# Optimization experiments

Hardware: AMD Instinct MI355X
Metric: run time of the kernel (lower is better)

Reference implementation:

```python
import math
import jax
import jax.numpy as jnp
from jax import lax
import numpy as np

D_MODEL = 2048
BATCH = 4
SEQ = 2048
DEPTH = 2

CTX_LEN = 256
GRID_W = 64
EPS = 1e-6
N_BRANCH = 3

POOL_WINDOWS = (2, 4, 8, 16)
POOL_WIDTH = D_MODEL // 2
POOL_GROUP = POOL_WIDTH // len(POOL_WINDOWS)

DIFF_HEADS = 8
DIFF_HEAD_DIM = 64
DIFF_VDIM = 2 * DIFF_HEAD_DIM
DIFF_WIDTH = DIFF_HEADS * DIFF_VDIM
ROPE_THETA = 10000.0
Q_BLOCK = 128

GLA_HEADS = 4
GLA_DV = D_MODEL // 2 // GLA_HEADS
GLA_DK = GLA_DV // 2
GLA_KW = GLA_HEADS * GLA_DK
GLA_VW = GLA_HEADS * GLA_DV
GLA_RANK = 16
GLA_NORMALIZER = 16.0
GLA_CHUNK = 64

IN_SIZES = (POOL_WIDTH, POOL_WIDTH,
            DIFF_WIDTH, DIFF_WIDTH, DIFF_WIDTH, DIFF_WIDTH,
            GLA_KW, GLA_KW, GLA_VW, GLA_VW,
            GLA_RANK, GLA_RANK,
            N_BRANCH * D_MODEL)
D_IN = sum(IN_SIZES)


def split_in(z):
    idx = np.cumsum(IN_SIZES)[:-1].tolist()
    return jnp.split(z, idx, axis=-1)


def rms_norm(x, gain):
    xf = x.astype(jnp.float32)
    y = xf * lax.rsqrt(jnp.mean(xf * xf, axis=-1, keepdims=True) + EPS)
    return (y * gain.astype(jnp.float32)).astype(x.dtype)


def axial_rope(rows, cols):
    n_freq = DIFF_HEAD_DIM // 4
    inv = ROPE_THETA ** (-jnp.arange(n_freq, dtype=jnp.float32) / n_freq)
    ang = jnp.concatenate([rows.astype(jnp.float32)[:, None] * inv,
                           cols.astype(jnp.float32)[:, None] * inv], axis=-1)
    return jnp.cos(ang), jnp.sin(ang)


def apply_rope(t, cos, sin):
    half = DIFF_HEAD_DIM // 2
    tf = t.astype(jnp.float32)
    t1, t2 = tf[..., :half], tf[..., half:]
    cs = cos[None, :, None, None, :]
    sn = sin[None, :, None, None, :]
    return jnp.concatenate([t1 * cs - t2 * sn, t2 * cs + t1 * sn], axis=-1).astype(t.dtype)


def pool_mix(u, w_grp, scale):
    B, L, _ = u.shape
    uf = u.astype(jnp.float32)
    cs = jnp.concatenate([jnp.zeros_like(uf[:, :1]), jnp.cumsum(uf, axis=1)], axis=1)
    t = jnp.arange(L)
    groups = []
    for gi, w in enumerate(POOL_WINDOWS):
        sl = slice(gi * POOL_GROUP, (gi + 1) * POOL_GROUP)
        hi = jnp.clip(t + w // 2, 0, L)
        lo = jnp.clip(t - w // 2, 0, L)
        cnt = (hi - lo).astype(jnp.float32)[None, :, None]
        mean = (cs[:, hi, sl] - cs[:, lo, sl]) / cnt
        groups.append(mean - uf[:, :, sl])
    d = jnp.stack(groups, axis=2)
    y = jnp.einsum('blgc,gcd->blgd', d, w_grp.astype(jnp.float32)).reshape(B, L, POOL_WIDTH)
    return (y * scale.astype(jnp.float32)).astype(u.dtype)


def diff_attend(q, k, v, lam):
    s = jnp.einsum('bqhjd,bkhjd->bhjqk', q, k).astype(jnp.float32) * DIFF_HEAD_DIM ** -0.5
    p = jax.nn.softmax(s, axis=-1)
    a = p[:, :, 0] - lam * p[:, :, 1]
    return jnp.einsum('bhqk,bkhe->bqhe', a.astype(v.dtype), v)


def diff_post(o, subln, lambda_init):
    B, L = o.shape[:2]
    return (rms_norm(o, subln) * (1.0 - lambda_init)).reshape(B, L, DIFF_WIDTH)


def gla_log_decay(lr, w2, b):
    return jax.nn.log_sigmoid((lr @ w2 + b).astype(jnp.float32)) / GLA_NORMALIZER


def gla_chunk_scan(q, k, v, g, s0):
    B, L, H, _ = q.shape
    n = L // GLA_CHUNK
    C = GLA_CHUNK

    def chunks(t):
        return jnp.moveaxis(t.reshape(B, n, C, H, t.shape[-1]), 1, 0)

    lower = jnp.tril(jnp.ones((C, C), dtype=bool))[None, :, :, None, None]

    def step(s, inp):
        qc, kc, vc, gc = inp
        b = jnp.cumsum(gc, axis=1)
        o = jnp.einsum('bthk,bhkv->bthv', qc * jnp.exp(b), s)
        rel = jnp.exp(jnp.where(lower, b[:, :, None] - b[:, None], -jnp.inf))
        att = jnp.einsum('bthk,btshk,bshk->bhts', qc, rel, kc)
        o = o + jnp.einsum('bhts,bshv->bthv', att, vc)
        b_last = b[:, -1]
        s = s * jnp.exp(b_last)[..., None] + jnp.einsum(
            'bshk,bshv->bhkv', kc * jnp.exp(b_last[:, None] - b), vc)
        return s, o

    s, o = lax.scan(step, s0, (chunks(q), chunks(k), chunks(v), chunks(g)))
    return jnp.moveaxis(o, 0, 1).reshape(B, L, H, v.shape[-1]), s


def gla_final_state(k, v, g):
    b = jnp.cumsum(g, axis=1)
    return jnp.einsum('blhk,blhv->bhkv', k * jnp.exp(b[:, -1:] - b), v)


def gla_post(o, gain, gate):
    B, L = o.shape[:2]
    return rms_norm(o, gain).reshape(B, L, GLA_VW).astype(gate.dtype) * jax.nn.silu(gate)


def flip(t):
    return jnp.flip(t, axis=1)


def merge_branches(pool_o, diff_o, gla_o, mg, wbp, wbd, wbg, w_out):
    gp, gd, gg = jnp.split(jax.nn.sigmoid(mg), N_BRANCH, axis=-1)
    y = gp * (pool_o @ wbp) + gd * (diff_o @ wbd) + gg * (gla_o @ wbg)
    return y @ w_out


def hybrid_layer(x, ctx, c, c_ctx, cos, sin, norm_g, w_ada, b_ada, w_in, pool_w, pool_scale,
                 q_norm, k_norm, lam_q1, lam_k1, lam_q2, lam_k2, subln,
                 wgf, bgf, wgb, bgb, gla_norm, wbp, wbd, wbg, w_out,
                 lambda_init, need_ctx_out):
    B, L, _ = x.shape
    Lc = ctx.shape[1]
    shift, scale, gate = jnp.split(jax.nn.silu(c) @ w_ada + b_ada, 3, axis=-1)
    shift_c, scale_c, gate_c = jnp.split(jax.nn.silu(c_ctx) @ w_ada + b_ada, 3, axis=-1)
    h = rms_norm(x, norm_g) * (1.0 + scale[:, None]) + shift[:, None]
    hc = rms_norm(ctx, norm_g) * (1.0 + scale_c) + shift_c
    (pu, pg, dq, dk, dv, dg, gq, gk, gv, gg, glf, glb, mg) = split_in(h @ w_in)
    (pu_c, pg_c, dq_c, dk_c, dv_c, dg_c, gq_c, gk_c, gv_c, gg_c, glf_c, glb_c, mg_c) = split_in(hc @ w_in)

    pool_l = pool_mix(pu, pool_w, pool_scale) * jax.nn.silu(pg)

    def qk_heads(t, gain):
        return rms_norm(t.reshape(t.shape[0], t.shape[1], DIFF_HEADS, 2, DIFF_HEAD_DIM), gain)

    lam = (jnp.exp(jnp.sum(lam_q1.astype(jnp.float32) * lam_k1.astype(jnp.float32)))
           - jnp.exp(jnp.sum(lam_q2.astype(jnp.float32) * lam_k2.astype(jnp.float32)))
           + lambda_init)
    q_l = apply_rope(qk_heads(dq, q_norm), cos, sin)
    k_l = apply_rope(qk_heads(dk, k_norm), cos, sin)
    v_l = dv.reshape(B, L, DIFF_HEADS, DIFF_VDIM)
    k_c = qk_heads(dk_c, k_norm)
    v_c = dv_c.reshape(B, Lc, DIFF_HEADS, DIFF_VDIM)
    k_all = jnp.concatenate([k_c, k_l], axis=1)
    v_all = jnp.concatenate([v_c, v_l], axis=1)
    nb = L // Q_BLOCK
    qb = jnp.swapaxes(q_l.reshape(B, nb, Q_BLOCK, DIFF_HEADS, 2, DIFF_HEAD_DIM), 0, 1)
    o_l = lax.map(lambda qq: diff_attend(qq, k_all, v_all, lam), qb)
    o_l = jnp.swapaxes(o_l, 0, 1).reshape(B, L, DIFF_HEADS, DIFF_VDIM)
    diff_l = diff_post(o_l, subln, lambda_init) * jax.nn.silu(dg)

    def gla_inputs(tq, tk, tv, tlf, tlb):
        n = tq.shape[1]
        q_ = (tq.astype(jnp.float32) * GLA_DK ** -0.5).reshape(B, n, GLA_HEADS, GLA_DK)
        k_ = tk.astype(jnp.float32).reshape(B, n, GLA_HEADS, GLA_DK)
        v_ = tv.astype(jnp.float32).reshape(B, n, GLA_HEADS, GLA_DV)
        gf_ = gla_log_decay(tlf, wgf, bgf).reshape(B, n, GLA_HEADS, GLA_DK)
        gb_ = gla_log_decay(tlb, wgb, bgb).reshape(B, n, GLA_HEADS, GLA_DK)
        return q_, k_, v_, gf_, gb_

    ql, kl, vl, gfl, gbl = gla_inputs(gq, gk, gv, glf, glb)
    qc, kc, vc, gfc, gbc = gla_inputs(gq_c, gk_c, gv_c, glf_c, glb_c)
    s0 = jnp.zeros((B, GLA_HEADS, GLA_DK, GLA_DV), jnp.float32)
    if need_ctx_out:
        oc_f, s_f = gla_chunk_scan(qc, kc, vc, gfc, s0)
        oc_b, s_b = gla_chunk_scan(flip(qc), flip(kc), flip(vc), flip(gbc), s0)
        gla_c = gla_post(oc_f + flip(oc_b), gla_norm, gg_c)
    else:
        s_f = gla_final_state(kc, vc, gfc)
        s_b = gla_final_state(flip(kc), flip(vc), flip(gbc))
    ol_f, _ = gla_chunk_scan(ql, kl, vl, gfl, s_f)
    ol_b, _ = gla_chunk_scan(flip(ql), flip(kl), flip(vl), flip(gbl), s_b)
    gla_l = gla_post(ol_f + flip(ol_b), gla_norm, gg)

    x_new = x + gate[:, None] * merge_branches(pool_l, diff_l, gla_l, mg, wbp, wbd, wbg, w_out)
    if need_ctx_out:
        pool_c = pool_mix(pu_c, pool_w, pool_scale) * jax.nn.silu(pg_c)
        q_c = qk_heads(dq_c, q_norm)
        o_c = diff_attend(q_c, k_c, v_c, lam)
        diff_c = diff_post(o_c, subln, lambda_init) * jax.nn.silu(dg_c)
        ctx_new = ctx + gate_c * merge_branches(pool_c, diff_c, gla_c, mg_c, wbp, wbd, wbg, w_out)
    else:
        ctx_new = ctx
    return x_new, ctx_new


def setup_inputs(seed: int = 0) -> dict:
    key = jax.random.key(seed)
    ks = jax.random.split(key, 32)
    D = D_MODEL
    NL = DEPTH

    def nrm(k, shape, s):
        return jax.random.normal(k, shape, jnp.float32) * s

    return {
        "x": nrm(ks[0], (BATCH, SEQ, D), 1.0),
        "c": nrm(ks[1], (BATCH, D), 1.0),
        "ctx": nrm(ks[2], (BATCH, CTX_LEN, D), 1.0),
        "c_ctx": nrm(ks[3], (D,), 1.0),
        "norm_g": 1.0 + nrm(ks[4], (NL, D), 0.02),
        "w_ada": nrm(ks[5], (NL, D, 3 * D), 0.5 * D ** -0.5),
        "b_ada": nrm(ks[6], (NL, 3 * D), 0.01),
        "w_in": nrm(ks[7], (NL, D, D_IN), D ** -0.5),
        "pool_w": nrm(ks[8], (NL, len(POOL_WINDOWS), POOL_GROUP, POOL_GROUP), POOL_GROUP ** -0.5),
        "pool_scale": 1.0 + nrm(ks[9], (NL, POOL_WIDTH), 0.02),
        "diff_q_norm": 1.0 + nrm(ks[10], (NL, DIFF_HEAD_DIM), 0.02),
        "diff_k_norm": 1.0 + nrm(ks[11], (NL, DIFF_HEAD_DIM), 0.02),
        "diff_lam_q1": nrm(ks[12], (NL, DIFF_HEAD_DIM), 0.1),
        "diff_lam_k1": nrm(ks[13], (NL, DIFF_HEAD_DIM), 0.1),
        "diff_lam_q2": nrm(ks[14], (NL, DIFF_HEAD_DIM), 0.1),
        "diff_lam_k2": nrm(ks[15], (NL, DIFF_HEAD_DIM), 0.1),
        "diff_subln": 1.0 + nrm(ks[16], (NL, DIFF_VDIM), 0.02),
        "gla_w_gate_f": nrm(ks[17], (NL, GLA_RANK, GLA_KW), GLA_RANK ** -0.5),
        "gla_b_gate_f": nrm(ks[18], (NL, GLA_KW), 0.01),
        "gla_w_gate_b": nrm(ks[19], (NL, GLA_RANK, GLA_KW), GLA_RANK ** -0.5),
        "gla_b_gate_b": nrm(ks[20], (NL, GLA_KW), 0.01),
        "gla_norm": 1.0 + nrm(ks[21], (NL, GLA_DV), 0.02),
        "w_branch_pool": nrm(ks[22], (NL, POOL_WIDTH, D), POOL_WIDTH ** -0.5),
        "w_branch_diff": nrm(ks[23], (NL, DIFF_WIDTH, D), DIFF_WIDTH ** -0.5),
        "w_branch_gla": nrm(ks[24], (NL, GLA_VW, D), GLA_VW ** -0.5),
        "w_out": nrm(ks[25], (NL, D, D), D ** -0.5),
    }


def reference(x, c, ctx, c_ctx, norm_g, w_ada, b_ada, w_in, pool_w, pool_scale,
              diff_q_norm, diff_k_norm, diff_lam_q1, diff_lam_k1, diff_lam_q2, diff_lam_k2,
              diff_subln, gla_w_gate_f, gla_b_gate_f, gla_w_gate_b, gla_b_gate_b, gla_norm,
              w_branch_pool, w_branch_diff, w_branch_gla, w_out):
    L = x.shape[1]
# ... rest of the reference not shown
```

## Files before the change

kernel.hip:

```cpp
#include <hip/hip_runtime.h>
#include <hip/hip_cooperative_groups.h>
#include <cstdio>
#include <cstdint>
namespace cg = cooperative_groups;

#ifndef MK_N_LAUNCHES
#define MK_N_LAUNCHES 1
#endif

#define LAS __attribute__((address_space(3)))
typedef unsigned short bf16_t;
typedef short bf16x8 __attribute__((ext_vector_type(8)));
typedef float f32x4 __attribute__((ext_vector_type(4)));
typedef float f32x16 __attribute__((ext_vector_type(16)));
typedef unsigned u32x4 __attribute__((ext_vector_type(4)));
typedef unsigned u32x2 __attribute__((ext_vector_type(2)));

constexpr int DM = 2048, NB = 4, SEQ = 2048, LC = 256, ML = NB * SEQ, MC = NB * LC, MT = ML + MC;
constexpr int DIN = 15392, NZ = 15616;
constexpr int ZC_PU = 0, ZC_PG = 1024, ZC_DQ = 2048, ZC_DK = 3072, ZC_DV = 4096, ZC_DG = 5120, ZC_GQ = 6144, ZC_GK = 6656, ZC_GV = 7168, ZC_GG = 8192, ZC_LR = 9216, ZC_MG = 9472;
constexpr int LK = LC + SEQ;
constexpr float EPS = 1e-6f, LOG2E = 1.4426950408889634f;
constexpr int NPH = 15;

// ... 489 lines not shown
                    for (int e = 0; e < 4; ++e) { af += lf[e] * wf[4 * r4 + e]; ab += lb[e] * wb[4 * r4 + e]; } }
                gf[i].x = logsig_f(af.x) * (1.f / 16.f); gf[i].y = logsig_f(af.y) * (1.f / 16.f);
                gb[i].x = logsig_f(ab.x) * (1.f / 16.f); gb[i].y = logsig_f(ab.y) * (1.f / 16.f); sf += gf[i]; sb += gb[i]; }
            *(LAS f32x2v*)(segs + seg * 128 + 2 * cp) = sf; *(LAS f32x2v*)(segs + 1024 + seg * 128 + 2 * cp) = sb;
            __syncthreads();
            f32x2v pf = {0.f, 0.f}, pb = {0.f, 0.f}, totf = {0.f, 0.f}, totb = {0.f, 0.f};
#pragma unroll
            for (int s2 = 0; s2 < 8; ++s2) { const f32x2v vf = *(const LAS f32x2v*)(segs + s2 * 128 + 2 * cp), vb = *(const LAS f32x2v*)(segs + 1024 + s2 * 128 + 2 * cp);
                totf += vf; totb += vb; if (s2 < seg) { pf += vf; pb += vb; } }
            unsigned* gq0 = (unsigned*)(ws + OFF_GQ), *gq1 = (unsigned*)(ws + OFF_GQ + SZ_G);
            unsigned* gk0 = (unsigned*)(ws + OFF_GK), *gk1 = (unsigned*)(ws + OFF_GK + SZ_G);
            bf16_t* gh0 = (bf16_t*)(ws + OFF_GH), *gh1 = (bf16_t*)(ws + OFF_GH + SZ_G);
            f32x2v h0[8], h1[8];
#pragma unroll
            for (int i = 0; i < 8; ++i) { const int t = seg * 8 + i;
                pf += gf[i]; const f32x2v bs = totb - pb; pb += gb[i];
                const size_t row = rb + t;
                const unsigned qw = *(const unsigned*)(z + row * NZ + ZC_GQ + ch), kw = *(const unsigned*)(z + row * NZ + ZC_GK + ch);
                const float q0 = bflo(qw) * 0.08838834764831845f, q1 = bfhi(qw) * 0.08838834764831845f, k0 = bflo(kw), k1 = bfhi(kw);
                const size_t o = (row * 512 + ch) >> 1;
                gq0[o] = cvt_pk_bf16(q0 * __expf(pf.x), q1 * __expf(pf.y)); gk0[o] = cvt_pk_bf16(k0 * __expf(-pf.x), k1 * __expf(-pf.y));
                gq1[o] = cvt_pk_bf16(q0 * __expf(bs.x), q1 * __expf(bs.y)); gk1[o] = cvt_pk_bf16(k0 * __expf(-bs.x), k1 * __expf(-bs.y));
                h0[i].x = k0 * __expf(totf.x - pf.x); h0[i].y = k1 * __expf(totf.y - pf.y);
                h1[i].x = k0 * __expf(totb.x - bs.x); h1[i].y = k1 * __expf(totb.y - bs.y); }
            {
#pragma unroll
                for (int cc = 0; cc < 2; ++cc) { u32x4 w0, w1;
                    w0.x = cvt_pk_bf16(h0[0][cc], h0[1][cc]); w0.y = cvt_pk_bf16(h0[2][cc], h0[3][cc]); w0.z = cvt_pk_bf16(h0[4][cc], h0[5][cc]); w0.w = cvt_pk_bf16(h0[6][cc], h0[7][cc]);
                    w1.x = cvt_pk_bf16(h1[0][cc], h1[1][cc]); w1.y = cvt_pk_bf16(h1[2][cc], h1[3][cc]); w1.z = cvt_pk_bf16(h1[4][cc], h1[5][cc]); w1.w = cvt_pk_bf16(h1[6][cc], h1[7][cc]);
                    const size_t oh = ((size_t)c * 512 + ch + cc) * 64 + seg * 8;
                    *(u32x4*)(gh0 + oh) = w0; *(u32x4*)(gh1 + oh) = w1; } }
            if (seg == 0) { float* dec = (float*)(ws + OFF_DEC);
                *(f32x2v*)(dec + (size_t)c * 512 + ch) = (f32x2v){__expf(totf.x), __expf(totf.y)}; *(f32x2v*)(dec + (size_t)(144 + c) * 512 + ch) = (f32x2v){__expf(totb.x), __expf(totb.y)}; }
            __syncthreads();
        } else if (it < 864) {
            const int rb = 32 * (it - 576); if (!need_ctx && rb >= ML) continue;
            const int seq0 = rb < ML ? (rb / SEQ) * SEQ : ML + ((rb - ML) / LC) * LC; const int L = rb < ML ? SEQ : LC;
            const int ts = rb - seq0;
            bf16_t* dp = (bf16_t*)(ws + OFF_DPOOL); bf16_t* pgt = (bf16_t*)(ws + OFF_PGATE);
#pragma unroll
            for (int i = 0; i < 12; ++i) { const int idx = tid + 512 * i, rr = idx >> 7, c8 = (idx & 127) * 8, p = ts - 8 + rr;
                if (p >= 0 && p < L) *(LAS u32x4*)(lds + rr * 2048 + c8 * 2) = *(const u32x4*)(z + (size_t)(seq0 + p) * NZ + ZC_PU + c8); }
            __syncthreads();
            const int ch8 = 8 * (tid & 127), tg = tid >> 7, hw = 1 << (ch8 >> 8);
            const int tl0 = ts + 8 * tg;
            float psc[8];
            { const float* pp = inp(I_POOLS) + l * 1024 + ch8; const f32x4 p0 = *(const f32x4*)pp, p1 = *(const f32x4*)(pp + 4);
#pragma unroll
              for (int e = 0; e < 4; ++e) { psc[e] = p0[e]; psc[4 + e] = p1[e]; } }
            u32x4 pgw[8];
#pragma unroll
            for (int t = 0; t < 8; ++t) pgw[t] = *(const u32x4*)(z + (size_t)(seq0 + tl0 + t) * NZ + ZC_PG + ch8);
            const LAS unsigned char* lc = lds + ch8 * 2 - (ts - 8) * 2048;
            float sm[8] = {0.f, 0.f, 0.f, 0.f, 0.f, 0.f, 0.f, 0.f};
            { const int lo = max(tl0 - hw, 0), hi = min(tl0 + hw, L);
              for (int p = lo; p < hi; ++p) { float u[8]; unpack8(*(const LAS u32x4*)(lc + p * 2048), u);
#pragma unroll
                  for (int e = 0; e < 8; ++e) sm[e] += u[e]; } }
#pragma unroll
            for (int t = 0; t < 8; ++t) { const int tl = tl0 + t; const int lo = max(tl - hw, 0), hi = min(tl + hw, L);
                const float rc = __builtin_amdgcn_rcpf((float)(hi - lo));
                float cur[8], pgv[8], ua[8], ur[8];
                unpack8(*(const LAS u32x4*)(lc + tl * 2048), cur); unpack8(pgw[t], pgv);
                unpack8(*(const LAS u32x4*)(lc + min(tl + hw, L - 1) * 2048), ua); unpack8(*(const LAS u32x4*)(lc + max(tl - hw, 0) * 2048), ur);
                const float ma = (tl + hw < L) ? 1.f : 0.f, mr = (tl - hw >= 0) ? 1.f : 0.f;
                u32x4 wd, wg;
                wd.x = cvt_pk_bf16(sm[0] * rc - cur[0], sm[1] * rc - cur[1]); wd.y = cvt_pk_bf16(sm[2] * rc - cur[2], sm[3] * rc - cur[3]);
                wd.z = cvt_pk_bf16(sm[4] * rc - cur[4], sm[5] * rc - cur[5]); wd.w = cvt_pk_bf16(sm[6] * rc - cur[6], sm[7] * rc - cur[7]);
                wg.x = cvt_pk_bf16(psc[0] * silu_f(pgv[0]), psc[1] * silu_f(pgv[1])); wg.y = cvt_pk_bf16(psc[2] * silu_f(pgv[2]), psc[3] * silu_f(pgv[3]));
                wg.z = cvt_pk_bf16(psc[4] * silu_f(pgv[4]), psc[5] * silu_f(pgv[5])); wg.w = cvt_pk_bf16(psc[6] * silu_f(pgv[6]), psc[7] * silu_f(pgv[7]));
                const size_t o = (size_t)(seq0 + tl) * 1024 + ch8;
                *(u32x4*)(dp + o) = wd; *(u32x4*)(pgt + o) = wg;
#pragma unroll
                for (int e = 0; e < 8; ++e) sm[e] += ma * ua[e] - mr * ur[e]; }
            __syncthreads();
        } else {
            const int vi = it - 864, isg = vi >= 288, vj = isg ? vi - 288 : vi, c = vj >> 1, hv = vj & 1, rb = 64 * c;
            int b, key0; if (rb < ML) { b = rb >> 11; key0 = LC + (rb & 2047); } else { b = (rb - ML) >> 8; key0 = (rb - ML) & 255; }
            bf16_t* vT = (bf16_t*)(ws + OFF_VT); bf16_t* gvT = (bf16_t*)(ws + OFF_GVT);
#pragma unroll
            for (int i = 0; i < 8; ++i) { const int idx = tid + 512 * i, key = idx & 63, c8 = (idx >> 6) * 8;
                const u32x4 w = *(const u32x4*)(z + (size_t)(rb + key) * NZ + (isg ? ZC_GV : ZC_DV) + hv * 512 + c8);
                const unsigned ww[4] = {w.x, w.y, w.z, w.w}; const int pos = isg ? key : vt_pos(key);
#pragma unroll
                for (int e = 0; e < 8; ++e) *(LAS bf16_t*)(lds + (c8 + e) * 144 + pos * 2) = (bf16_t)((e & 1) ? (ww[e >> 1] >> 16) : (ww[e >> 1] & 0xffffu)); }
            __syncthreads();
#pragma unroll
            for (int i = 0; i < 8; ++i) { const int idx = tid + 512 * i, col = idx >> 3, k8 = idx & 7, colg = hv * 512 + col, h = colg >> 7, v = colg & 127;
                bf16_t* dst = isg ? gvT + ((size_t)c * 1024 + colg) * 64 + k8 * 8 : vT + ((size_t)(b * 8 + h) * 128 + v) * LK + key0 + k8 * 8;
                *(u32x4*)dst = *(const LAS u32x4*)(lds + col * 144 + k8 * 16); }
            __syncthreads();
        }
    }
    {
        const int gw = BID * 8 + wave, NGW = G * 8;
        bf16_t* qn = (bf16_t*)(ws + OFF_QN); bf16_t* qnc = (bf16_t*)(ws + OFF_QNC); bf16_t* kn = (bf16_t*)(ws + OFF_KN);
        for (int it = gw; it < MT * 2; it += NGW) {
            const int row = it >> 1, which = it & 1;
            const bool isctx = row >= ML; int b, t; if (!isctx) { b = row >> 11; t = row & 2047; } else { b = (row - ML) >> 8; t = (row - ML) & 255; }
            const bf16_t* zr = z + (size_t)row * NZ;
            {
                if (which == 0 && isctx && !need_ctx) continue;
                float x[16]; const bf16_t* src = zr + (which == 0 ? ZC_DQ : ZC_DK) + 16 * lane;
                unpack8(*(const u32x4*)src, x); unpack8(*(const u32x4*)(src + 8), x + 8);
                float ss = 0.f;
#pragma unroll
                for (int e = 0; e < 16; ++e) ss += x[e] * x[e];
                ss += __shfl_xor(ss, 1); ss += __shfl_xor(ss, 2);
                const float rstd = rsqrtf(ss * (1.f / 64.f) + EPS);
                const int m = lane & 3, sh = lane >> 2, h = sh >> 1, j = sh & 1;
                const float* gain = (which == 0 ? inp(I_QNORM) : inp(I_KNORM)) + l * 64 + 16 * m;
                float y[16];
#pragma unroll
                for (int e = 0; e < 16; ++e) y[e] = x[e] * rstd * gain[e];
                if (!isctx) {
                    const float posf = (float)((m & 1) ? (t & 63) : (t >> 6));
#pragma unroll
                    for (int e = 0; e < 16; ++e) { const float yp = __shfl_xor(y[e], 2);
                        const float ang = posf * exp2f(-(float)e * 0.8304820237218405f);
                        const float cs = __cosf(ang), sn = __sinf(ang);
                        y[e] = (m < 2) ? (y[e] * cs - yp * sn) : (y[e] * cs + yp * sn); }
                }
                bf16_t* dst;
                if (which == 0) {
#pragma unroll
                    for (int e = 0; e < 16; ++e) y[e] *= 0.125f * LOG2E;
                    dst = isctx ? qnc + (((size_t)(b * 8 + h) * 2 + j) * LC + t) * 64 + 16 * m : qn + (((size_t)(b * 8 + h) * 2 + j) * SEQ + t) * 64 + 16 * m;
                } else dst = kn + (((size_t)(b * 8 + h) * 2 + j) * LK + (isctx ? t : LC + t)) * 64 + 16 * m;
                u32x4 w0, w1;
                w0.x = cvt_pk_bf16(y[0], y[1]); w0.y = cvt_pk_bf16(y[2], y[3]); w0.z = cvt_pk_bf16(y[4], y[5]); w0.w = cvt_pk_bf16(y[6], y[7]);
                w1.x = cvt_pk_bf16(y[8], y[9]); w1.y = cvt_pk_bf16(y[10], y[11]); w1.z = cvt_pk_bf16(y[12], y[13]); w1.w = cvt_pk_bf16(y[14], y[15]);
                *(u32x4*)dst = w0; *(u32x4*)(dst + 8) = w1;
            }
        }
    }
}

constexpr int GL_Q = 0, GL_K = 17408, GL_KH = 34816, GL_VT = 53248, GL_ATT = 57856, GL_ST = 67072;
__device__ __forceinline__ void gla_unit(const Args& a, int l, LAS unsigned char* lds, int item) {
    const int tid = opaque_tid(), lane = tid & 63, w = __builtin_amdgcn_readfirstlane(tid >> 6);
    const int vs = item & 7, dir = (item >> 3) & 1, h = (item >> 4) & 3, b = item >> 6;
    const bool need_ctx = (l == 0);
    unsigned char* ws = opaque_ptr(a.ws);
    const bf16_t* z = (const bf16_t*)(ws + OFF_Z);
    const bf16_t* gq = (const bf16_t*)(ws + OFF_GQ + dir * SZ_G) + h * 128;
    const bf16_t* gk = (const bf16_t*)(ws + OFF_GK + dir * SZ_G) + h * 128;
    const bf16_t* gh = (const bf16_t*)(ws + OFF_GH + dir * SZ_G) + (size_t)h * 128 * 64;
    const float* dec = (const float*)(ws + OFF_DEC) + (size_t)dir * 144 * 512 + h * 128;
    bf16_t* od = (bf16_t*)(ws + OFF_OF + (size_t)dir * MT * 1024 * 2) + h * 256 + vs * 32;
    const bf16_t* gvt = (const bf16_t*)(ws + OFF_GVT) + (size_t)(h * 256 + vs * 32) * 64;
    const int fr = lane & 15, fq = lane >> 4;
    f32x4 sacc[2] = {(f32x4){0.f, 0.f, 0.f, 0.f}, (f32x4){0.f, 0.f, 0.f, 0.f}};
    for (int i = tid; i < 32 * 136 / 2; i += 512) ((LAS unsigned*)(lds + GL_ST))[i] = 0u;
    u32x4 rq[2], rk[2], rh[2], rv; float rdec;
    auto rowbase = [&](int s) -> int { if (s < 4) { const int ci = dir == 0 ? s : 3 - s; return ML + b * LC + 64 * ci; } const int ci = dir == 0 ? s - 4 : 35 - s; return b * SEQ + 64 * ci; };
#define GLA_LOAD(s) do { const int _rb = rowbase(s); _Pragma("unroll") for (int _i = 0; _i < 2; ++_i) { const int _idx = tid + 512 * _i, _r = _idx >> 4, _c = (_idx & 15) * 8; const size_t _o = (size_t)(_rb + _r) * 512 + _c; \
        rq[_i] = *(const u32x4*)(gq + _o); rk[_i] = *(const u32x4*)(gk + _o); rh[_i] = *(const u32x4*)(gh + ((size_t)(_rb >> 6) * 512 + (_idx >> 3)) * 64 + (_idx & 7) * 8); } \
        if (tid < 256) rv = *(const u32x4*)(gvt + ((size_t)(_rb >> 6) * 1024 + (tid >> 3)) * 64 + (tid & 7) * 8); \
        rdec = dec[(size_t)(_rb >> 6) * 512 + 16 * w + fr]; } while (0)
    GLA_LOAD(0);
    for (int s = 0; s < 36; ++s) {
        const int rb = rowbase(s);
        const float dk = rdec;
#pragma unroll
        for (int i = 0; i < 2; ++i) { const int idx = tid + 512 * i, r = idx >> 4, c = (idx & 15) * 8;
            *(LAS u32x4*)(lds + GL_Q + r * 272 + c * 2) = rq[i]; *(LAS u32x4*)(lds + GL_K + r * 272 + c * 2) = rk[i];
            *(LAS u32x4*)(lds + GL_KH + (idx >> 3) * 144 + (idx & 7) * 16) = rh[i]; }
        if (tid < 256) *(LAS u32x4*)(lds + GL_VT + (tid >> 3) * 144 + (tid & 7) * 16) = rv;
        __syncthreads();
        if (s + 1 < 36) GLA_LOAD(s + 1);
        {
            const int tt = w >> 1;
#pragma unroll
            for (int si = 0; si < 2; ++si) { const int st = 2 * (w & 1) + si; f32x4 acc = (f32x4){0.f, 0.f, 0.f, 0.f};
#pragma unroll
                for (int kk = 0; kk < 4; ++kk) { const bf16x8 af = *(const LAS bf16x8*)(lds + GL_Q + (16 * tt + fr) * 272 + (32 * kk + 8 * fq) * 2);
                    const bf16x8 bfr = *(const LAS bf16x8*)(lds + GL_K + (16 * st + fr) * 272 + (32 * kk + 8 * fq) * 2);
                    acc = __builtin_amdgcn_mfma_f32_16x16x32_bf16(af, bfr, acc, 0, 0, 0); }
#pragma unroll
                for (int j = 0; j < 4; ++j) { const int t = 16 * tt + 4 * fq + j, sc = 16 * st + fr; const bool keep = dir == 0 ? (sc <= t) : (sc >= t);
                    *(LAS bf16_t*)(lds + GL_ATT + t * 144 + sc * 2) = f2bf(keep ? acc[j] : 0.f); } }
        }
#pragma unroll
        for (int vt = 0; vt < 2; ++vt) { f32x4 acc = sacc[vt] * dk;
#pragma unroll
            for (int kk = 0; kk < 2; ++kk) { const bf16x8 af = *(const LAS bf16x8*)(lds + GL_VT + (16 * vt + fr) * 144 + (32 * kk + 8 * fq) * 2);
                const bf16x8 bfr = *(const LAS bf16x8*)(lds + GL_KH + (16 * w + fr) * 144 + (32 * kk + 8 * fq) * 2);
                acc = __builtin_amdgcn_mfma_f32_16x16x32_bf16(af, bfr, acc, 0, 0, 0); }
            sacc[vt] = acc; }
        __syncthreads();
        {
            const int tt = w >> 1, vt = w & 1; f32x4 acc = (f32x4){0.f, 0.f, 0.f, 0.f};
#pragma unroll
            for (int kk = 0; kk < 4; ++kk) { const bf16x8 af = *(const LAS bf16x8*)(lds + GL_Q + (16 * tt + fr) * 272 + (32 * kk + 8 * fq) * 2);
                const bf16x8 bfr = *(const LAS bf16x8*)(lds + GL_ST + (16 * vt + fr) * 272 + (32 * kk + 8 * fq) * 2);
                acc = __builtin_amdgcn_mfma_f32_16x16x32_bf16(af, bfr, acc, 0, 0, 0); }
#pragma unroll
            for (int kk = 0; kk < 2; ++kk) { const bf16x8 af = *(const LAS bf16x8*)(lds + GL_ATT + (16 * tt + fr) * 144 + (32 * kk + 8 * fq) * 2);
                const bf16x8 bfr = *(const LAS bf16x8*)(lds + GL_VT + (16 * vt + fr) * 144 + (32 * kk + 8 * fq) * 2);
                acc = __builtin_amdgcn_mfma_f32_16x16x32_bf16(af, bfr, acc, 0, 0, 0); }
            if (s >= 4 || need_ctx) {
#pragma unroll
                for (int j = 0; j < 4; ++j) od[(size_t)(rb + 16 * tt + 4 * fq + j) * 1024 + 16 * vt + fr] = f2bf(acc[j]); }
        }
        __syncthreads();
#pragma unroll
        for (int vt = 0; vt < 2; ++vt)
#pragma unroll
            for (int j = 0; j < 4; ++j) *(LAS bf16_t*)(lds + GL_ST + (16 * vt + 4 * fq + j) * 272 + (16 * w + fr) * 2) = f2bf(sacc[vt][j]);
    }
    __syncthreads();
#undef GLA_LOAD
}

constexpr int AT_BUF = 36864, AT_K = 0, AT_V = 18432;
template <bool SHIFT>
__device__ __forceinline__ void attn_unit(LAS unsigned char* lds, const bf16_t* qbase, int Lq, int q0, const bf16_t* kbase, const bf16_t* vtbase, int nkeys,
                                          float c2, float lam, float post_scale, const float* subln, const bf16_t* dg, bf16_t* outp, int row0) {
    const int tid = opaque_tid(), lane = tid & 63, w = __builtin_amdgcn_readfirstlane(tid >> 6), q32 = lane & 31, hi = lane >> 5;
    const int j = w >> 2, qg = w & 3;
    bf16x8 qf[4];
#pragma unroll
    for (int kk = 0; kk < 4; ++kk) qf[kk] = *(const bf16x8*)(qbase + ((size_t)j * Lq + q0 + 32 * qg + q32) * 64 + 16 * kk + 8 * hi);
    f32x16 o[4];
#pragma unroll
    for (int vt = 0; vt < 4; ++vt)
#pragma unroll
        for (int r = 0; r < 16; ++r) o[vt][r] = 0.f;
    float lsum = 0.f;
    const int nt = nkeys >> 6;
    u32x4 skA[2], svA[2];
#define AT_LOAD(sk, sv, i) do { _Pragma("unroll") for (int _c = 0; _c < 2; ++_c) { const int _idx = tid + 512 * _c; \
        sk[_c] = *(const u32x4*)(kbase + ((size_t)(_idx >> 9) * LK + 64 * (i) + ((_idx & 511) >> 3)) * 64 + (_idx & 7) * 8); \
        sv[_c] = *(const u32x4*)(vtbase + (size_t)(_idx >> 3) * LK + 64 * (i) + (_idx & 7) * 8); } } while (0)
#define AT_STORE(sk, sv, p) do { _Pragma("unroll") for (int _c = 0; _c < 2; ++_c) { const int _idx = tid + 512 * _c; \
        *(LAS u32x4*)(lds + (p) * AT_BUF + AT_K + ((_idx >> 9) * 64 + ((_idx & 511) >> 3)) * 144 + (_idx & 7) * 16) = sk[_c]; \
        *(LAS u32x4*)(lds + (p) * AT_BUF + AT_V + (_idx >> 3) * 144 + (_idx & 7) * 16) = sv[_c]; } } while (0)
#define AT_KF(kb, kk) (*(const LAS bf16x8*)(Kb + (32 * (kb) + q32) * 144 + (16 * (kk) + 8 * hi) * 2))
#define AT_VF(ks, vt) (*(const LAS bf16x8*)(Vb + (32 * (vt) + q32) * 144 + (16 * (ks) + 8 * hi) * 2))
#define AT_TILE(p) do { \
        LAS unsigned char* Kb = lds + (p) * AT_BUF + AT_K + j * (64 * 144); LAS unsigned char* Vb = lds + (p) * AT_BUF + AT_V; \
        bf16x8 kf[4], vf[4], vg[4]; \
        _Pragma("unroll") for (int kk = 0; kk < 4; ++kk) kf[kk] = AT_KF(0, kk); \
        _Pragma("unroll") for (int kb = 0; kb < 2; ++kb) { \
            _Pragma("unroll") for (int vt = 0; vt < 4; ++vt) vf[vt] = AT_VF(2 * kb, vt); \
            __builtin_amdgcn_sched_barrier(0); \
            f32x16 s; \
            _Pragma("unroll") for (int r = 0; r < 16; ++r) s[r] = 0.f; \
            _Pragma("unroll") for (int kk = 0; kk < 4; ++kk) s = __builtin_amdgcn_mfma_f32_32x32x16_bf16(kf[kk], qf[kk], s, 0, 0, 0); \
            __builtin_amdgcn_sched_barrier(0); \
            _Pragma("unroll") for (int vt = 0; vt < 4; ++vt) vg[vt] = AT_VF(2 * kb + 1, vt); \
            if (kb == 0) { _Pragma("unroll") for (int kk = 0; kk < 4; ++kk) kf[kk] = AT_KF(1, kk); } \
            __builtin_amdgcn_sched_barrier(0); \
            _Pragma("unroll") for (int r = 0; r < 16; ++r) { s[r] = __builtin_amdgcn_exp2f(SHIFT ? s[r] - c2 : s[r]); lsum += s[r]; } \
            u32x4 pw0, pw1; \
            pw0.x = cvt_pk_bf16(s[0], s[1]); pw0.y = cvt_pk_bf16(s[2], s[3]); pw0.z = cvt_pk_bf16(s[4], s[5]); pw0.w = cvt_pk_bf16(s[6], s[7]); \
            pw1.x = cvt_pk_bf16(s[8], s[9]); pw1.y = cvt_pk_bf16(s[10], s[11]); pw1.z = cvt_pk_bf16(s[12], s[13]); pw1.w = cvt_pk_bf16(s[14], s[15]); \
            const bf16x8 pb0 = __builtin_bit_cast(bf16x8, pw0), pb1 = __builtin_bit_cast(bf16x8, pw1); \
            _Pragma("unroll") for (int vt = 0; vt < 4; ++vt) o[vt] = __builtin_amdgcn_mfma_f32_32x32x16_bf16(vf[vt], pb0, o[vt], 0, 0, 0); \
            _Pragma("unroll") for (int vt = 0; vt < 4; ++vt) o[vt] = __builtin_amdgcn_mfma_f32_32x32x16_bf16(vg[vt], pb1, o[vt], 0, 0, 0); \
            __builtin_amdgcn_sched_barrier(0); \
        } } while (0)
    AT_LOAD(skA, svA, 0); AT_STORE(skA, svA, 0);
    __syncthreads();
    for (int i = 0; i < nt; i += 2) {
        AT_LOAD(skA, svA, i + 1);
        AT_TILE(0);
        AT_STORE(skA, svA, 1);
        __syncthreads();
        if (i + 2 < nt) AT_LOAD(skA, svA, i + 2);
        AT_TILE(1);
        if (i + 2 < nt) AT_STORE(skA, svA, 0);
        __syncthreads();
    }
#undef AT_TILE
#undef AT_KF
#undef AT_VF
#undef AT_LOAD
#undef AT_STORE
    lsum += __shfl_xor(lsum, 32);
    LAS float* xch = (LAS float*)lds + (size_t)qg * 4096 + lane;
    if (j == 1) {
        const float sc = lam / lsum;
#pragma unroll
        for (int vt = 0; vt < 4; ++vt)
#pragma unroll
            for (int r = 0; r < 16; ++r) xch[(vt * 16 + r) * 64] = o[vt][r] * sc;
    }
    __syncthreads();
    if (j == 0) {
        const float i0 = 1.f / lsum;
        float ss = 0.f;
#pragma unroll
        for (int vt = 0; vt < 4; ++vt)
#pragma unroll
            for (int r = 0; r < 16; ++r) { const float v = o[vt][r] * i0 - xch[(vt * 16 + r) * 64]; o[vt][r] = v; ss += v * v; }
        ss += __shfl_xor(ss, 32);
        const float rstd = rsqrtf(ss * (1.f / 128.f) + EPS) * post_scale;
        const size_t row = (size_t)row0 + 32 * qg + q32;
#pragma unroll
        for (int vt = 0; vt < 4; ++vt)
#pragma unroll
            for (int g4 = 0; g4 < 4; ++g4) {
                const int v0 = 32 * vt + 8 * g4 + 4 * hi;
                const u32x2 gz = *(const u32x2*)(dg + row * NZ + v0);
                const f32x4 sl = *(const f32x4*)(subln + v0);
                const float r0 = o[vt][4 * g4 + 0] * rstd * sl[0] * silu_f(bflo(gz.x)), r1 = o[vt][4 * g4 + 1] * rstd * sl[1] * silu_f(bfhi(gz.x));
                const float r2 = o[vt][4 * g4 + 2] * rstd * sl[2] * silu_f(bflo(gz.y)), r3 = o[vt][4 * g4 + 3] * rstd * sl[3] * silu_f(bfhi(gz.y));
                u32x2 wv; wv.x = cvt_pk_bf16(r0, r1); wv.y = cvt_pk_bf16(r2, r3);
                *(u32x2*)(outp + row * 1024 + v0) = wv;
            }
    }
    __syncthreads();
}

__device__ __forceinline__ void phase_mix(const Args& a, int l, LAS unsigned char* lds) {
    const int G = opaque_s(gridDim.x);
    unsigned char* ws = opaque_ptr(a.ws);
    const bool need_ctx = (l == 0);
#ifndef NO_GLA
    for (int it = BID; it < 256; it += G) gla_unit(a, l, lds, ((it & 7) * 4 + (it >> 6)) * 8 + ((it >> 3) & 7));
#if defined(REPEAT_SUB) && REPEAT_SUB == 1
    for (int it = BID; it < 256; it += G) gla_unit(a, l, lds, it);
#endif
#endif
#ifndef NO_ATT
    {
        const float* scal = (const float*)(ws + OFF_SCAL) + l * 4;
        const float lam = scal[0], c2 = scal[1], post = 1.f - scal[2];
        const bf16_t* z = (const bf16_t*)(ws + OFF_Z);
        const int nun = 512 + (need_ctx ? 64 : 0);
        const bool big = c2 > 48.f;
#define ATTN_UNIT(...) do { if (big) attn_unit<true>(__VA_ARGS__); else attn_unit<false>(__VA_ARGS__); } while (0)
#if defined(REPEAT_SUB) && REPEAT_SUB == 2
        for (int rep = 0; rep < 2; ++rep)
#endif
        for (int u = BID; u < nun; u += G) {
            if (u < 512) { const int vc = (u & 7) * 64 + (u >> 3), bh = vc >> 4, qb = vc & 15, b = bh >> 3, h = bh & 7;
                ATTN_UNIT(lds, (const bf16_t*)(ws + OFF_QN) + (size_t)bh * 2 * SEQ * 64, SEQ, 128 * qb, (const bf16_t*)(ws + OFF_KN) + (size_t)bh * 2 * LK * 64,
                          (const bf16_t*)(ws + OFF_VT) + (size_t)bh * 128 * LK, LK, c2, lam, post, inp(I_SUBLN) + l * 128, z + ZC_DG + h * 128, (bf16_t*)(ws + OFF_DIFFO) + h * 128, b * SEQ + 128 * qb);
            } else { const int uu = u - 512, bh = uu >> 1, qb = uu & 1, b = bh >> 3, h = bh & 7;
                ATTN_UNIT(lds, (const bf16_t*)(ws + OFF_QNC) + (size_t)bh * 2 * LC * 64, LC, 128 * qb, (const bf16_t*)(ws + OFF_KN) + (size_t)bh * 2 * LK * 64,
                          (const bf16_t*)(ws + OFF_VT) + (size_t)bh * 128 * LK, LC, c2, lam, post, inp(I_SUBLN) + l * 128, z + ZC_DG + h * 128, (bf16_t*)(ws + OFF_DIFFO) + h * 128, ML + b * LC + 128 * qb);
            }
        }
    }
#endif
#ifndef NO_POOL
    {
        const int Mrows = need_ctx ? MT : ML;
        pg8::Gemm g{(const bf16_t*)(ws + OFF_DPOOL), (const bf16_t*)(ws + OFF_POOLT + (size_t)l * SZ_POOLT), Mrows, 1024, 256, 1024, 256, 256};
        pg8::StaticOrder S; S.init(Mrows, 1024, G, BID);
        pg8::EpiPool E{(bf16_t*)(ws + OFF_POOLO), (const bf16_t*)(ws + OFF_PGATE)};
        pg8::gemm_phase<pg8::EpiPool, pg8::StaticOrder, true, true>(lds, g, S, E);
    }
#endif
}

__device__ __forceinline__ void phase_post(const Args& a, int l) {
    const int tid = opaque_tid(), lane = tid & 63, wave = tid >> 6, G = opaque_s(gridDim.x);
    const int gw = BID * 8 + wave, NGW = G * 8;
    unsigned char* ws = opaque_ptr(a.ws);
    const bf16_t* z = (const bf16_t*)(ws + OFF_Z);
    const bf16_t* of = (const bf16_t*)(ws + OFF_OF); const bf16_t* ob = of + (size_t)MT * 1024;
    bf16_t* go = (bf16_t*)(ws + OFF_GLAO);
// ... 176 lines not shown
```

Baseline: 2.401 ms.

## Keep GLA intra-chunk scores in registers and double-buffer chunk prefetch

Reworks the chunked GLA loop. Each wave now computes the transposed masked Q·K^T tile for its query rows and packs it straight into MFMA B-operand registers, so the P·V product is fused with the state product and the LDS round-trip and one barrier per chunk go away. KH and VT tiles are written to LDS with a permuted column order so the register-packed scores line up with the MFMA reduction layout. Loads are prefetched two chunks ahead using two register sets, and outputs are written as packed bf16 pairs. The cost is higher register pressure, which could lower occupancy, and a more intricate layout permutation that must stay consistent.

```diff
diff --git a/kernel.hip b/kernel.hip
--- a/kernel.hip
+++ b/kernel.hip
@@ -665,65 +665,130 @@
     const int fr = lane & 15, fq = lane >> 4;
     f32x4 sacc[2] = {(f32x4){0.f, 0.f, 0.f, 0.f}, (f32x4){0.f, 0.f, 0.f, 0.f}};
     for (int i = tid; i < 32 * 136 / 2; i += 512) ((LAS unsigned*)(lds + GL_ST))[i] = 0u;
-    u32x4 rq[2], rk[2], rh[2], rv; float rdec;
+    u32x4 rqA[2], rkA[2], rhA[2], rvA, rqB[2], rkB[2], rhB[2], rvB; float rdecA, rdecB;
     auto rowbase = [&](int s) -> int { if (s < 4) { const int ci = dir == 0 ? s : 3 - s; return ML + b * LC + 64 * ci; } const int ci = dir == 0 ? s - 4 : 35 - s; return b * SEQ + 64 * ci; };
-#define GLA_LOAD(s) do { const int _rb = rowbase(s); _Pragma("unroll") for (int _i = 0; _i < 2; ++_i) { const int _idx = tid + 512 * _i, _r = _idx >> 4, _c = (_idx & 15) * 8; const size_t _o = (size_t)(_rb + _r) * 512 + _c; \
-        rq[_i] = *(const u32x4*)(gq + _o); rk[_i] = *(const u32x4*)(gk + _o); rh[_i] = *(const u32x4*)(gh + ((size_t)(_rb >> 6) * 512 + (_idx >> 3)) * 64 + (_idx & 7) * 8); } \
-        if (tid < 256) rv = *(const u32x4*)(gvt + ((size_t)(_rb >> 6) * 1024 + (tid >> 3)) * 64 + (tid & 7) * 8); \
-        rdec = dec[(size_t)(_rb >> 6) * 512 + 16 * w + fr]; } while (0)
-    GLA_LOAD(0);
-    for (int s = 0; s < 36; ++s) {
+#define GLA_LOADA(s) do { const int _rb = rowbase(s); _Pragma("unroll") for (int _i = 0; _i < 2; ++_i) { const int _idx = tid + 512 * _i, _r = _idx >> 4, _c = (_idx & 15) * 8; const size_t _o = (size_t)(_rb + _r) * 512 + _c; \
+        rqA[_i] = *(const u32x4*)(gq + _o); rkA[_i] = *(const u32x4*)(gk + _o); rhA[_i] = *(const u32x4*)(gh + ((size_t)(_rb >> 6) * 512 + (_idx >> 3)) * 64 + (_idx & 7) * 8); } \
+        if (tid < 256) rvA = *(const u32x4*)(gvt + ((size_t)(_rb >> 6) * 1024 + (tid >> 3)) * 64 + (tid & 7) * 8); \
+        rdecA = dec[(size_t)(_rb >> 6) * 512 + 16 * w + fr]; } while (0)
+#define GLA_LOADB(s) do { const int _rb = rowbase(s); _Pragma("unroll") for (int _i = 0; _i < 2; ++_i) { const int _idx = tid + 512 * _i, _r = _idx >> 4, _c = (_idx & 15) * 8; const size_t _o = (size_t)(_rb + _r) * 512 + _c; \
+        rqB[_i] = *(const u32x4*)(gq + _o); rkB[_i] = *(const u32x4*)(gk + _o); rhB[_i] = *(const u32x4*)(gh + ((size_t)(_rb >> 6) * 512 + (_idx >> 3)) * 64 + (_idx & 7) * 8); } \
+        if (tid < 256) rvB = *(const u32x4*)(gvt + ((size_t)(_rb >> 6) * 1024 + (tid >> 3)) * 64 + (tid & 7) * 8); \
+        rdecB = dec[(size_t)(_rb >> 6) * 512 + 16 * w + fr]; } while (0)
+    GLA_LOADA(0); GLA_LOADB(1);
+    for (int s0_ = 0; s0_ < 36; s0_ += 2) {
+      { const int s = s0_;
         const int rb = rowbase(s);
-        const float dk = rdec;
+        const float dk = rdecA;
 #pragma unroll
         for (int i = 0; i < 2; ++i) { const int idx = tid + 512 * i, r = idx >> 4, c = (idx & 15) * 8;
-            *(LAS u32x4*)(lds + GL_Q + r * 272 + c * 2) = rq[i]; *(LAS u32x4*)(lds + GL_K + r * 272 + c * 2) = rk[i];
-            *(LAS u32x4*)(lds + GL_KH + (idx >> 3) * 144 + (idx & 7) * 16) = rh[i]; }
-        if (tid < 256) *(LAS u32x4*)(lds + GL_VT + (tid >> 3) * 144 + (tid & 7) * 16) = rv;
+            *(LAS u32x4*)(lds + GL_Q + r * 272 + c * 2) = rqA[i]; *(LAS u32x4*)(lds + GL_K + r * 272 + c * 2) = rkA[i];
+            const int s0 = (idx & 7) * 8, p1 = (s0 & 32) + 8 * ((s0 & 15) >> 2) + 4 * ((s0 >> 4) & 1);
+            *(LAS u32x2*)(lds + GL_KH + (idx >> 3) * 144 + p1 * 2) = (u32x2){rhA[i].x, rhA[i].y}; *(LAS u32x2*)(lds + GL_KH + (idx >> 3) * 144 + (p1 + 8) * 2) = (u32x2){rhA[i].z, rhA[i].w}; }
+        if (tid < 256) { const int s0 = (tid & 7) * 8, p1 = (s0 & 32) + 8 * ((s0 & 15) >> 2) + 4 * ((s0 >> 4) & 1);
+            *(LAS u32x2*)(lds + GL_VT + (tid >> 3) * 144 + p1 * 2) = (u32x2){rvA.x, rvA.y}; *(LAS u32x2*)(lds + GL_VT + (tid >> 3) * 144 + (p1 + 8) * 2) = (u32x2){rvA.z, rvA.w}; }
         __syncthreads();
-        if (s + 1 < 36) GLA_LOAD(s + 1);
+        if (s + 2 < 36) GLA_LOADA(s + 2);
+        const int tt = w >> 1, vt = w & 1;
+        bf16x8 pb[2];
         {
-            const int tt = w >> 1;
-#pragma unroll
-            for (int si = 0; si < 2; ++si) { const int st = 2 * (w & 1) + si; f32x4 acc = (f32x4){0.f, 0.f, 0.f, 0.f};
-#pragma unroll
-                for (int kk = 0; kk < 4; ++kk) { const bf16x8 af = *(const LAS bf16x8*)(lds + GL_Q + (16 * tt + fr) * 272 + (32 * kk + 8 * fq) * 2);
-                    const bf16x8 bfr = *(const LAS bf16x8*)(lds + GL_K + (16 * st + fr) * 272 + (32 * kk + 8 * fq) * 2);
+            f32x4 at[4];
+#pragma unroll
+            for (int st = 0; st < 4; ++st) { f32x4 acc = (f32x4){0.f, 0.f, 0.f, 0.f};
+#pragma unroll
+                for (int kk = 0; kk < 4; ++kk) { const bf16x8 af = *(const LAS bf16x8*)(lds + GL_K + (16 * st + fr) * 272 + (32 * kk + 8 * fq) * 2);
+                    const bf16x8 bfr = *(const LAS bf16x8*)(lds + GL_Q + (16 * tt + fr) * 272 + (32 * kk + 8 * fq) * 2);
                     acc = __builtin_amdgcn_mfma_f32_16x16x32_bf16(af, bfr, acc, 0, 0, 0); }
 #pragma unroll
-                for (int j = 0; j < 4; ++j) { const int t = 16 * tt + 4 * fq + j, sc = 16 * st + fr; const bool keep = dir == 0 ? (sc <= t) : (sc >= t);
-                    *(LAS bf16_t*)(lds + GL_ATT + t * 144 + sc * 2) = f2bf(keep ? acc[j] : 0.f); } }
+                for (int j = 0; j < 4; ++j) { const int sc = 16 * st + 4 * fq + j, t = 16 * tt + fr; const bool keep = dir == 0 ? (sc <= t) : (sc >= t); acc[j] = keep ? acc[j] : 0.f; }
+                at[st] = acc; }
+#pragma unroll
+            for (int p = 0; p < 2; ++p) { u32x4 pw; pw.x = cvt_pk_bf16(at[2 * p][0], at[2 * p][1]); pw.y = cvt_pk_bf16(at[2 * p][2], at[2 * p][3]);
+                pw.z = cvt_pk_bf16(at[2 * p + 1][0], at[2 * p + 1][1]); pw.w = cvt_pk_bf16(at[2 * p + 1][2], at[2 * p + 1][3]); pb[p] = __builtin_bit_cast(bf16x8, pw); }
         }
-#pragma unroll
-        for (int vt = 0; vt < 2; ++vt) { f32x4 acc = sacc[vt] * dk;
-#pragma unroll
-            for (int kk = 0; kk < 2; ++kk) { const bf16x8 af = *(const LAS bf16x8*)(lds + GL_VT + (16 * vt + fr) * 144 + (32 * kk + 8 * fq) * 2);
+        {
+            f32x4 acc = (f32x4){0.f, 0.f, 0.f, 0.f};
+#pragma unroll
+            for (int kk = 0; kk < 4; ++kk) { const bf16x8 af = *(const LAS bf16x8*)(lds + GL_ST + (16 * vt + fr) * 272 + (32 * kk + 8 * fq) * 2);
+                const bf16x8 bfr = *(const LAS bf16x8*)(lds + GL_Q + (16 * tt + fr) * 272 + (32 * kk + 8 * fq) * 2);
+                acc = __builtin_amdgcn_mfma_f32_16x16x32_bf16(af, bfr, acc, 0, 0, 0); }
+#pragma unroll
+            for (int p = 0; p < 2; ++p) { const bf16x8 af = *(const LAS bf16x8*)(lds + GL_VT + (16 * vt + fr) * 144 + (32 * p + 8 * fq) * 2);
+                acc = __builtin_amdgcn_mfma_f32_16x16x32_bf16(af, pb[p], acc, 0, 0, 0); }
+            if (s >= 4 || need_ctx) { u32x2 wv; wv.x = cvt_pk_bf16(acc[0], acc[1]); wv.y = cvt_pk_bf16(acc[2], acc[3]);
+                *(u32x2*)(od + (size_t)(rb + 16 * tt + fr) * 1024 + 16 * vt + 4 * fq) = wv; }
+        }
+#pragma unroll
+        for (int vt2 = 0; vt2 < 2; ++vt2) { f32x4 acc = sacc[vt2] * dk;
+#pragma unroll
+            for (int kk = 0; kk < 2; ++kk) { const bf16x8 af = *(const LAS bf16x8*)(lds + GL_VT + (16 * vt2 + fr) * 144 + (32 * kk + 8 * fq) * 2);
                 const bf16x8 bfr = *(const LAS bf16x8*)(lds + GL_KH + (16 * w + fr) * 144 + (32 * kk + 8 * fq) * 2);
                 acc = __builtin_amdgcn_mfma_f32_16x16x32_bf16(af, bfr, acc, 0, 0, 0); }
-            sacc[vt] = acc; }
+            sacc[vt2] = acc; }
         __syncthreads();
+#pragma unroll
+        for (int vt = 0; vt < 2; ++vt)
+#pragma unroll
+            for (int j = 0; j < 4; ++j) *(LAS bf16_t*)(lds + GL_ST + (16 * vt + 4 * fq + j) * 272 + (16 * w + fr) * 2) = f2bf(sacc[vt][j]);
+      }
+      { const int s = s0_ + 1;
+        const int rb = rowbase(s);
+        const float dk = rdecB;
+#pragma unroll
+        for (int i = 0; i < 2; ++i) { const int idx = tid + 512 * i, r = idx >> 4, c = (idx & 15) * 8;
+            *(LAS u32x4*)(lds + GL_Q + r * 272 + c * 2) = rqB[i]; *(LAS u32x4*)(lds + GL_K + r * 272 + c * 2) = rkB[i];
+            const int s0 = (idx & 7) * 8, p1 = (s0 & 32) + 8 * ((s0 & 15) >> 2) + 4 * ((s0 >> 4) & 1);
+            *(LAS u32x2*)(lds + GL_KH + (idx >> 3) * 144 + p1 * 2) = (u32x2){rhB[i].x, rhB[i].y}; *(LAS u32x2*)(lds + GL_KH + (idx >> 3) * 144 + (p1 + 8) * 2) = (u32x2){rhB[i].z, rhB[i].w}; }
+        if (tid < 256) { const int s0 = (tid & 7) * 8, p1 = (s0 & 32) + 8 * ((s0 & 15) >> 2) + 4 * ((s0 >> 4) & 1);
+            *(LAS u32x2*)(lds + GL_VT + (tid >> 3) * 144 + p1 * 2) = (u32x2){rvB.x, rvB.y}; *(LAS u32x2*)(lds + GL_VT + (tid >> 3) * 144 + (p1 + 8) * 2) = (u32x2){rvB.z, rvB.w}; }
+        __syncthreads();
+        if (s + 2 < 36) GLA_LOADB(s + 2);
+        const int tt = w >> 1, vt = w & 1;
+        bf16x8 pb[2];
         {
-            const int tt = w >> 1, vt = w & 1; f32x4 acc = (f32x4){0.f, 0.f, 0.f, 0.f};
-#pragma unroll
-            for (int kk = 0; kk < 4; ++kk) { const bf16x8 af = *(const LAS bf16x8*)(lds + GL_Q + (16 * tt + fr) * 272 + (32 * kk + 8 * fq) * 2);
-                const bf16x8 bfr = *(const LAS bf16x8*)(lds + GL_ST + (16 * vt + fr) * 272 + (32 * kk + 8 * fq) * 2);
+            f32x4 at[4];
+#pragma unroll
+            for (int st = 0; st < 4; ++st) { f32x4 acc = (f32x4){0.f, 0.f, 0.f, 0.f};
+#pragma unroll
+                for (int kk = 0; kk < 4; ++kk) { const bf16x8 af = *(const LAS bf16x8*)(lds + GL_K + (16 * st + fr) * 272 + (32 * kk + 8 * fq) * 2);
+                    const bf16x8 bfr = *(const LAS bf16x8*)(lds + GL_Q + (16 * tt + fr) * 272 + (32 * kk + 8 * fq) * 2);
+                    acc = __builtin_amdgcn_mfma_f32_16x16x32_bf16(af, bfr, acc, 0, 0, 0); }
+#pragma unroll
+                for (int j = 0; j < 4; ++j) { const int sc = 16 * st + 4 * fq + j, t = 16 * tt + fr; const bool keep = dir == 0 ? (sc <= t) : (sc >= t); acc[j] = keep ? acc[j] : 0.f; }
+                at[st] = acc; }
+#pragma unroll
+            for (int p = 0; p < 2; ++p) { u32x4 pw; pw.x = cvt_pk_bf16(at[2 * p][0], at[2 * p][1]); pw.y = cvt_pk_bf16(at[2 * p][2], at[2 * p][3]);
+                pw.z = cvt_pk_bf16(at[2 * p + 1][0], at[2 * p + 1][1]); pw.w = cvt_pk_bf16(at[2 * p + 1][2], at[2 * p + 1][3]); pb[p] = __builtin_bit_cast(bf16x8, pw); }
+        }
+        {
+            f32x4 acc = (f32x4){0.f, 0.f, 0.f, 0.f};
+#pragma unroll
+            for (int kk = 0; kk < 4; ++kk) { const bf16x8 af = *(const LAS bf16x8*)(lds + GL_ST + (16 * vt + fr) * 272 + (32 * kk + 8 * fq) * 2);
+                const bf16x8 bfr = *(const LAS bf16x8*)(lds + GL_Q + (16 * tt + fr) * 272 + (32 * kk + 8 * fq) * 2);
                 acc = __builtin_amdgcn_mfma_f32_16x16x32_bf16(af, bfr, acc, 0, 0, 0); }
 #pragma unroll
-            for (int kk = 0; kk < 2; ++kk) { const bf16x8 af = *(const LAS bf16x8*)(lds + GL_ATT + (16 * tt + fr) * 144 + (32 * kk + 8 * fq) * 2);
-                const bf16x8 bfr = *(const LAS bf16x8*)(lds + GL_VT + (16 * vt + fr) * 144 + (32 * kk + 8 * fq) * 2);
+            for (int p = 0; p < 2; ++p) { const bf16x8 af = *(const LAS bf16x8*)(lds + GL_VT + (16 * vt + fr) * 144 + (32 * p + 8 * fq) * 2);
+                acc = __builtin_amdgcn_mfma_f32_16x16x32_bf16(af, pb[p], acc, 0, 0, 0); }
+            if (s >= 4 || need_ctx) { u32x2 wv; wv.x = cvt_pk_bf16(acc[0], acc[1]); wv.y = cvt_pk_bf16(acc[2], acc[3]);
+                *(u32x2*)(od + (size_t)(rb + 16 * tt + fr) * 1024 + 16 * vt + 4 * fq) = wv; }
+        }
+#pragma unroll
+        for (int vt2 = 0; vt2 < 2; ++vt2) { f32x4 acc = sacc[vt2] * dk;
+#pragma unroll
+            for (int kk = 0; kk < 2; ++kk) { const bf16x8 af = *(const LAS bf16x8*)(lds + GL_VT + (16 * vt2 + fr) * 144 + (32 * kk + 8 * fq) * 2);
+                const bf16x8 bfr = *(const LAS bf16x8*)(lds + GL_KH + (16 * w + fr) * 144 + (32 * kk + 8 * fq) * 2);
                 acc = __builtin_amdgcn_mfma_f32_16x16x32_bf16(af, bfr, acc, 0, 0, 0); }
-            if (s >= 4 || need_ctx) {
-#pragma unroll
-                for (int j = 0; j < 4; ++j) od[(size_t)(rb + 16 * tt + 4 * fq + j) * 1024 + 16 * vt + fr] = f2bf(acc[j]); }
-        }
+            sacc[vt2] = acc; }
         __syncthreads();
 #pragma unroll
         for (int vt = 0; vt < 2; ++vt)
 #pragma unroll
             for (int j = 0; j < 4; ++j) *(LAS bf16_t*)(lds + GL_ST + (16 * vt + 4 * fq + j) * 272 + (16 * w + fr) * 2) = f2bf(sacc[vt][j]);
+      }
     }
     __syncthreads();
-#undef GLA_LOAD
+#undef GLA_LOADA
+#undef GLA_LOADB
 }
 
 constexpr int AT_BUF = 36864, AT_K = 0, AT_V = 18432;
```

After: 2.380 ms. About the same (-0.9%).
